# Kernel tuning notes

Measured on AMD Instinct MI355X. Metric: run time of the kernel, lower is better.

Reference implementation:

```python
import math
import jax
import jax.numpy as jnp
from jax import lax
import numpy as np

D_MODEL = 1024
BATCH = 4
SEQ = 8192
DEPTH = 2

GRID_W = 64
CTX_LEN = 256
MLA_HEADS = 8
MLA_Q_RANK = 256
MLA_KV_RANK = 128
MLA_NOPE = 64
MLA_ROPE = 32
MLA_V = 64
MLA_QK = MLA_NOPE + MLA_ROPE
MLA_W = MLA_HEADS * MLA_V
SWA_HEADS = 8
SWA_KV_HEADS = 2
SWA_DIM = 64
SWA_W = SWA_HEADS * SWA_DIM
WINDOW = 128
DIFF_HEADS = 4
DIFF_DIM = 64
DIFF_W = DIFF_HEADS * 2 * DIFF_DIM
D_FF = 4 * D_MODEL
N_MOD = 6
Q_BLOCK = 128
ROPE_BASE = 10000.0
EPS = 1e-6
NEG_INF = -1e30
MLA_SCALE = MLA_QK ** -0.5
SWA_SCALE = SWA_DIM ** -0.5
DIFF_SCALE = DIFF_DIM ** -0.5
IN_SPLITS = (MLA_Q_RANK, MLA_KV_RANK, MLA_ROPE,
             SWA_HEADS * SWA_DIM, SWA_KV_HEADS * SWA_DIM, SWA_KV_HEADS * SWA_DIM,
             DIFF_W, DIFF_W, DIFF_W,
             D_MODEL, D_MODEL, D_MODEL)
IN_COLS = sum(IN_SPLITS)


def rms_norm(x, g):
    xf = x.astype(jnp.float32)
    y = xf * lax.rsqrt(jnp.mean(xf * xf, axis=-1, keepdims=True) + EPS)
    return (y * g.astype(jnp.float32)).astype(x.dtype)


def modulate(x, shift, scale):
    return x * (1.0 + scale) + shift


def axial_rope_tables(n_tokens, rot_dim):
    rows = n_tokens // GRID_W
    row = jnp.repeat(jnp.arange(rows), GRID_W).astype(jnp.float32)
    col = jnp.tile(jnp.arange(GRID_W), rows).astype(jnp.float32)
    half = rot_dim // 2
    freqs = ROPE_BASE ** (-jnp.arange(0, half, 2, dtype=jnp.float32) / half)
    ar = row[:, None] * freqs
    ac = col[:, None] * freqs
    return (jnp.cos(ar), jnp.sin(ar), jnp.cos(ac), jnp.sin(ac))


def _rotate_half(x, cos, sin):
    n = x.shape[-1] // 2
    x1, x2 = x[..., :n], x[..., n:]
    cos = cos[:, None, :].astype(x.dtype)
    sin = sin[:, None, :].astype(x.dtype)
    return jnp.concatenate([x1 * cos - x2 * sin, x2 * cos + x1 * sin], axis=-1)


def axial_rope(x, tab):
    cr, sr, cc, sc = tab
    half = x.shape[-1] // 2
    return jnp.concatenate([_rotate_half(x[..., :half], cr, sr),
                            _rotate_half(x[..., half:], cc, sc)], axis=-1)


def split_columns(proj):
    cuts = np.cumsum(IN_SPLITS)[:-1].tolist()
    return jnp.split(proj, cuts, axis=-1)


def prep_stream(proj, rope_mla, rope_hd, g_q_lora, w_uq, g_kv_lora, w_ukv,
                g_mla_q, g_mla_k, g_swa_q, g_swa_k, g_diff_q, g_diff_k):
    B, L = proj.shape[:2]
    q_lat, kv_lat, k_pe, sq, sk, sv, dq, dk, dv, ga, gb, gc = split_columns(proj)
    mq = (rms_norm(q_lat, g_q_lora) @ w_uq).reshape(B, L, MLA_HEADS, MLA_QK)
    kv = (rms_norm(kv_lat, g_kv_lora) @ w_ukv).reshape(B, L, MLA_HEADS, MLA_NOPE + MLA_V)
    k_pe = jnp.broadcast_to(k_pe[:, :, None, :], (B, L, MLA_HEADS, MLA_ROPE))
    mk = jnp.concatenate([kv[..., :MLA_NOPE], k_pe], axis=-1)
    mv = kv[..., MLA_NOPE:]
    mq = rms_norm(mq, g_mla_q)
    mk = rms_norm(mk, g_mla_k)
    sq = rms_norm(sq.reshape(B, L, SWA_HEADS, SWA_DIM), g_swa_q)
    sk = rms_norm(sk.reshape(B, L, SWA_KV_HEADS, SWA_DIM), g_swa_k)
    sv = sv.reshape(B, L, SWA_KV_HEADS, SWA_DIM)
    dq = rms_norm(dq.reshape(B, L, 2 * DIFF_HEADS, DIFF_DIM), g_diff_q)
    dk = rms_norm(dk.reshape(B, L, 2 * DIFF_HEADS, DIFF_DIM), g_diff_k)
    dv = dv.reshape(B, L, DIFF_HEADS, 2 * DIFF_DIM)
    if rope_mla is not None:
        mq = jnp.concatenate([mq[..., :MLA_NOPE], axial_rope(mq[..., MLA_NOPE:], rope_mla)], axis=-1)
        mk = jnp.concatenate([mk[..., :MLA_NOPE], axial_rope(mk[..., MLA_NOPE:], rope_mla)], axis=-1)
        sq = axial_rope(sq, rope_hd)
        sk = axial_rope(sk, rope_hd)
        dq = axial_rope(dq, rope_hd)
        dk = axial_rope(dk, rope_hd)
    dq = dq.reshape(B, L, DIFF_HEADS, 2, DIFF_DIM)
    dk = dk.reshape(B, L, DIFF_HEADS, 2, DIFF_DIM)
    return {"mla": (mq, mk, mv), "swa": (sq, sk, sv),
            "diff": (dq[..., 0, :], dq[..., 1, :], dk[..., 0, :], dk[..., 1, :], dv),
            "gates": (ga, gb, gc)}


def sweep_query_blocks(fn, qs):
    B, L = qs[0].shape[:2]
    nb = L // Q_BLOCK
    blocks = tuple(jnp.swapaxes(q.reshape((B, nb, Q_BLOCK) + q.shape[2:]), 0, 1) for q in qs)
    out = lax.map(lambda a: fn(a[0], a[1]), (blocks, jnp.arange(nb)))
    return jnp.swapaxes(out, 0, 1).reshape((B, L) + out.shape[3:])


def mla_attend(q, k, v):
    s = jnp.einsum('bqhd,bkhd->bhqk', q, k).astype(jnp.float32) * MLA_SCALE
    p = jax.nn.softmax(s, axis=-1)
    return jnp.einsum('bhqk,bkhd->bqhd', p.astype(v.dtype), v)


def diff_attend(q1, q2, k1, k2, v, lam):
    s1 = jnp.einsum('bqhd,bkhd->bhqk', q1, k1).astype(jnp.float32) * DIFF_SCALE
    s2 = jnp.einsum('bqhd,bkhd->bhqk', q2, k2).astype(jnp.float32) * DIFF_SCALE
    p = jax.nn.softmax(s1, axis=-1) - lam * jax.nn.softmax(s2, axis=-1)
    return jnp.einsum('bhqk,bkhd->bqhd', p.astype(v.dtype), v)


def gqa_sink_attend(q, k, v, sink, valid):
    B, Lq, H, d = q.shape
    kvh = k.shape[2]
    G = H // kvh
    qg = q.reshape(B, Lq, kvh, G, d)
    s = jnp.einsum('bqkgd,bjkd->bkgqj', qg, k).astype(jnp.float32) * SWA_SCALE
    if valid is not None:
        s = jnp.where(valid, s, NEG_INF)
    sink_col = jnp.broadcast_to(sink.astype(jnp.float32).reshape(kvh, G)[None, :, :, None, None],
                                s.shape[:-1] + (1,))
    p = jax.nn.softmax(jnp.concatenate([s, sink_col], axis=-1), axis=-1)[..., :-1]
    o = jnp.einsum('bkgqj,bjkd->bqkgd', p.astype(v.dtype), v)
    return o.reshape(B, Lq, H, d)


def latent_mixers(lat, ctp, sink, lam):
    mq, mk, mv = lat["mla"]
    _, cmk, cmv = ctp["mla"]
    mk_all = jnp.concatenate([cmk, mk], axis=1)
    mv_all = jnp.concatenate([cmv, mv], axis=1)
    y_mla = sweep_query_blocks(lambda qb, b: mla_attend(qb[0], mk_all, mv_all), (mq,))
    sq, sk, sv = lat["swa"]
    _, csk, csv = ctp["swa"]
    L = sq.shape[1]
    n_ctx = csk.shape[1]
    pad = ((0, 0), (Q_BLOCK, Q_BLOCK), (0, 0), (0, 0))
    kp = jnp.pad(sk, pad)
    vp = jnp.pad(sv, pad)

    def swa_block(qb, b):
        start = b * Q_BLOCK
        kw = lax.dynamic_slice_in_dim(kp, start, 3 * Q_BLOCK, axis=1)
        vw = lax.dynamic_slice_in_dim(vp, start, 3 * Q_BLOCK, axis=1)
        qpos = start + jnp.arange(Q_BLOCK)
        kpos = start - Q_BLOCK + jnp.arange(3 * Q_BLOCK)
        win = (jnp.abs(qpos[:, None] - kpos[None, :]) <= WINDOW) & (kpos[None, :] >= 0) & (kpos[None, :] < L)
        valid = jnp.concatenate([jnp.ones((Q_BLOCK, n_ctx), dtype=bool), win], axis=1)
        return gqa_sink_attend(qb[0], jnp.concatenate([csk, kw], axis=1),
                               jnp.concatenate([csv, vw], axis=1), sink, valid)

    y_swa = sweep_query_blocks(swa_block, (sq,))
    q1, q2, k1, k2, dv = lat["diff"]
    _, _, ck1, ck2, cdv = ctp["diff"]
    k1_all = jnp.concatenate([ck1, k1], axis=1)
    k2_all = jnp.concatenate([ck2, k2], axis=1)
    dv_all = jnp.concatenate([cdv, dv], axis=1)
    y_diff = sweep_query_blocks(lambda qb, b: diff_attend(qb[0], qb[1], k1_all, k2_all, dv_all, lam), (q1, q2))
    return y_mla, y_swa, y_diff


def context_mixers(ctp, sink, lam):
    mq, mk, mv = ctp["mla"]
    sq, sk, sv = ctp["swa"]
    q1, q2, k1, k2, dv = ctp["diff"]
    return (mla_attend(mq, mk, mv), gqa_sink_attend(sq, sk, sv, sink, None),
            diff_attend(q1, q2, k1, k2, dv, lam))


def merge_branches(ys, gates, g_diff_sub, lam_init, w_up_mla, w_up_swa, w_up_diff, w_o):
    y_mla, y_swa, y_diff = ys
    ga, gb, gc = gates
    B, L = y_mla.shape[:2]
    y_diff = rms_norm(y_diff, g_diff_sub) * (1.0 - lam_init)
    m = (jax.nn.sigmoid(ga) * (y_mla.reshape(B, L, MLA_W) @ w_up_mla)
         + jax.nn.sigmoid(gb) * (y_swa.reshape(B, L, SWA_W) @ w_up_swa)
         + jax.nn.sigmoid(gc) * (y_diff.reshape(B, L, DIFF_W) @ w_up_diff))
    return m @ w_o


def sq_relu_mlp(h, w_in, w_out):
    return jnp.square(jax.nn.relu(h @ w_in)) @ w_out


def setup_inputs(seed: int = 0) -> dict:
    key = jax.random.key(seed)
    ks = jax.random.split(key, 31)
    f32 = jnp.float32

    def nrm(i, shape, scale):
        return jax.random.normal(ks[i], shape, f32) * scale

    def gain(i, shape):
        return 1.0 + 0.05 * jax.random.normal(ks[i], shape, f32)

    D = D_MODEL
    return {
        "x": nrm(0, (BATCH, SEQ, D), 1.0),
        "c": nrm(1, (BATCH, D), 1.0),
        "ctx": nrm(2, (BATCH, CTX_LEN, D), 1.0),
        "c_ctx": nrm(3, (D,), 1.0),
        "w_mod": nrm(4, (DEPTH, D, N_MOD * D), 0.5 * D ** -0.5),
        "b_mod": nrm(5, (DEPTH, N_MOD * D), 0.01),
        "g_norm_attn": gain(6, (DEPTH, D)),
        "g_norm_mlp": gain(7, (DEPTH, D)),
        "w_in": nrm(8, (DEPTH, D, IN_COLS), D ** -0.5),
        "g_q_lora": gain(9, (DEPTH, MLA_Q_RANK)),
        "w_uq": nrm(10, (DEPTH, MLA_Q_RANK, MLA_HEADS * MLA_QK), MLA_Q_RANK ** -0.5),
        "g_kv_lora": gain(11, (DEPTH, MLA_KV_RANK)),
        "w_ukv": nrm(12, (DEPTH, MLA_KV_RANK, MLA_HEADS * (MLA_NOPE + MLA_V)), MLA_KV_RANK ** -0.5),
        "g_mla_q": gain(13, (DEPTH, MLA_QK)),
        "g_mla_k": gain(14, (DEPTH, MLA_QK)),
        "w_up_mla": nrm(15, (DEPTH, MLA_W, D), MLA_W ** -0.5),
        "g_swa_q": gain(16, (DEPTH, SWA_DIM)),
        "g_swa_k": gain(17, (DEPTH, SWA_DIM)),
        "swa_sink": nrm(18, (DEPTH, SWA_HEADS), 0.5),
        "w_up_swa": nrm(19, (DEPTH, SWA_W, D), SWA_W ** -0.5),
        "g_diff_q": gain(20, (DEPTH, DIFF_DIM)),
        "g_diff_k": gain(21, (DEPTH, DIFF_DIM)),
        "lambda_q1": nrm(22, (DEPTH, DIFF_DIM), 0.1),
        "lambda_k1": nrm(23, (DEPTH, DIFF_DIM), 0.1),
        "lambda_q2": nrm(24, (DEPTH, DIFF_DIM), 0.1),
        "lambda_k2": nrm(25, (DEPTH, DIFF_DIM), 0.1),
        "g_diff_sub": gain(26, (DEPTH, 2 * DIFF_DIM)),
        "w_up_diff": nrm(27, (DEPTH, DIFF_W, D), DIFF_W ** -0.5),
        "w_o": nrm(28, (DEPTH, D, D), D ** -0.5),
        "w_mlp_in": nrm(29, (DEPTH, D, D_FF), D ** -0.5),
        "w_mlp_out": nrm(30, (DEPTH, D_FF, D), D_FF ** -0.5),
    }


def reference(x, c, ctx, c_ctx, w_mod, b_mod, g_norm_attn, g_norm_mlp, w_in,
# ... rest of the reference not shown
```

## Files before the change

### kernel.hip

```cpp
#include <hip/hip_runtime.h>
#include <hip/hip_cooperative_groups.h>
#include <cstdio>
#include <cstdint>
namespace cg = cooperative_groups;

typedef unsigned short bf16_t;
typedef short bf16x8 __attribute__((ext_vector_type(8)));
typedef short s16x4 __attribute__((ext_vector_type(4)));
typedef float f32x16 __attribute__((ext_vector_type(16)));
typedef float f32x4 __attribute__((ext_vector_type(4)));
typedef float f32x2 __attribute__((ext_vector_type(2)));
typedef __bf16 bf16x2_t __attribute__((ext_vector_type(2)));
typedef unsigned u32x2 __attribute__((ext_vector_type(2)));
typedef unsigned u32x4 __attribute__((ext_vector_type(4)));
#define LDS_AS __attribute__((address_space(3)))
#define DI __device__ __forceinline__

constexpr int D = 1024, NB = 4, SEQ = 8192, NCTX = 256;
constexpr int TL = NB * SEQ;
constexpr int TC = NB * NCTX;
constexpr int T = TL + TC;
constexpr int PN = 2720;
constexpr int C_QLAT = 0, C_KVLAT = 256, C_KPE = 384, C_SQ = 416, C_SK = 928, C_SV = 1056, C_DQ = 1184, C_DK = 1696, C_DV = 2208;
constexpr float EPS = 1e-6f;
// ... 190 lines not shown
  for (int t = blockIdx.x; t < 2 * 4240; t += gridDim.x) {
    const int l = t / 4240; int u = t % 4240;
    const float* src; int ld, K; bool is_win = false; size_t doff;
    if (u < 1472) { src = p.w_in + (size_t)l * 1024 * 5792; ld = 5792; K = 1024; is_win = true; doff = W_IN; }
    else if (u < 1520) { u -= 1472; src = p.w_uq + (size_t)l * 256 * 768; ld = 768; K = 256; doff = W_UQ; }
    else if (u < 1552) { u -= 1520; src = p.w_ukv + (size_t)l * 128 * 1024; ld = 1024; K = 128; doff = W_UKV; }
    else if (u < 1680) { u -= 1552; src = p.w_up_mla + (size_t)l * 512 * 1024; ld = 1024; K = 512; doff = W_UPM; }
    else if (u < 1808) { u -= 1680; src = p.w_up_swa + (size_t)l * 512 * 1024; ld = 1024; K = 512; doff = W_UPS; }
    else if (u < 1936) { u -= 1808; src = p.w_up_diff + (size_t)l * 512 * 1024; ld = 1024; K = 512; doff = W_UPD; }
    else if (u < 2192) { u -= 1936; src = p.w_o + (size_t)l * 1024 * 1024; ld = 1024; K = 1024; doff = W_O; }
    else if (u < 3216) { u -= 2192; src = p.w_mlp_in + (size_t)l * 1024 * 4096; ld = 4096; K = 1024; doff = W_M1; }
    else { u -= 3216; src = p.w_mlp_out + (size_t)l * 4096 * 1024; ld = 1024; K = 4096; doff = W_M2; }
    const int nkt = K >> 6, kt = u % nkt, nt = u / nkt;
    conv_tile(src, ld, K, kt * 64, nt * 64, is_win, p.WB + (size_t)l * W_LAYER + doff, tile, dry);
  }
}

DI void norm_phase(const Params& p, int l, int which, int dry) {
  const int tid_ = tidx(), lane = tid_ & 63, wave = tid_ >> 6;
  const float* g = (which == 0 ? p.g_norm_attn : p.g_norm_mlp) + l * 1024;
  const int shoff = which == 0 ? 0 : 3072, scoff = shoff + 1024;
  const int nrows = (which == 1 && l == 1) ? TL : T;
  const bool first = (which == 0 && l == 0);
  const float* px = opq(p.x); const float* pctx = opq(p.ctx); const float* pout = opq((const float*)p.out); const float* pcx = opq((const float*)p.CX);
  const float* slat = first ? px : pout; const float* sctx = first ? pctx : pcx;
  for (int row = blockIdx.x * 8 + wave; row < nrows; row += gridDim.x * 8) {
    const float* xr; int bidx;
    if (row < TL) { xr = slat + (size_t)row * 1024; bidx = row >> 13; }
    else { xr = sctx + (size_t)(row - TL) * 1024; bidx = 4; }
    const float* mod = p.modtab + (size_t)(l * 5 + bidx) * 6144;
    f32x4 v[4]; float ss = 0.f;
#pragma unroll
    for (int i = 0; i < 4; ++i) { v[i] = *(const f32x4*)(xr + i * 256 + lane * 4); ss += v[i][0] * v[i][0] + v[i][1] * v[i][1] + v[i][2] * v[i][2] + v[i][3] * v[i][3]; }
    ss = wave_sum(ss);
    const float rstd = rsqrtf(ss * (1.f / 1024.f) + EPS);
#pragma unroll
    for (int i = 0; i < 4; ++i) {
      const int col = i * 256 + lane * 4;
      const f32x4 gv = *(const f32x4*)(g + col), sh = *(const f32x4*)(mod + shoff + col), sc = *(const f32x4*)(mod + scoff + col);
      float o[4];
#pragma unroll
      for (int j = 0; j < 4; ++j) o[j] = (v[i][j] * rstd * gv[j]) * (1.f + sc[j]) + sh[j];
      u32x2 w = {pk2(o[0], o[1]), pk2(o[2], o[3])};
      if (!dry) *(u32x2*)(p.H + (size_t)row * 1024 + col) = w;
    }
  }
}

constexpr int GST = 49152;
DI void gemm_kloop(const bf16_t* Ag, int lda, int a_kstep, const bf16_t* Bg, int ldb, int nkt, f32x16 (&acc)[2][2], LDS_AS unsigned char* smem) {
  const int tid_ = tidx(), lane = tid_ & 63, wave = tid_ >> 6, h = lane >> 5, wm = wave >> 1, wn = wave & 1;
  unsigned aoff[4], boff[2];
#pragma unroll
  for (int i = 0; i < 4; ++i) {
    const int r = wave * 32 + i * 8 + (lane >> 3), c = (lane & 7) ^ ((r >> 1) & 7);
    aoff[i] = (unsigned)(r * lda + c * 8) * 2u;
  }
#pragma unroll
  for (int i = 0; i < 2; ++i) {
    const int r = wave * 16 + i * 8 + (lane >> 3), c = (lane & 7) ^ ((r >> 1) & 7);
    boff[i] = (unsigned)(r * ldb + c * 8) * 2u;
  }
  const unsigned dstA = (unsigned)__builtin_amdgcn_readfirstlane((int)(lds_u32(smem) + wave * 4096));
  const unsigned dstB = (unsigned)__builtin_amdgcn_readfirstlane((int)(lds_u32(smem) + 32768 + wave * 2048));
  const int swz = (lane >> 1) & 7;
  const int arow = (wm * 64 + (lane & 31)) * 128, brow = 32768 + (wn * 64 + (lane & 31)) * 128;
  asm volatile("s_waitcnt vmcnt(0)" ::: "memory");
  __syncthreads();
  auto issue = [&](int kt, int stg) {
    const char* An = (const char*)(Ag + (size_t)kt * a_kstep); const char* Bn = (const char*)(Bg + (size_t)kt * 64);
#pragma unroll
    for (int i = 0; i < 4; ++i) glds16a(An, aoff[i], dstA + stg * GST + i * 1024);
#pragma unroll
    for (int i = 0; i < 2; ++i) glds16a(Bn, boff[i], dstB + stg * GST + i * 1024);
  };
  issue(0, 0);
  if (nkt > 1) issue(1, 1);
  int st = 0;
#pragma unroll 1
  for (int kt = 0; kt < nkt; ++kt) {
    if (kt + 1 < nkt) asm volatile("s_waitcnt vmcnt(6)" ::: "memory"); else asm volatile("s_waitcnt vmcnt(0)" ::: "memory");
    __builtin_amdgcn_s_barrier();
    asm volatile("" ::: "memory");
    if (kt + 2 < nkt) issue(kt + 2, st >= 1 ? st - 1 : 2);
    LDS_AS unsigned char* sa = smem + st * GST;
#pragma unroll
    for (int s = 0; s < 4; ++s) {
      const int co = ((2 * s + h) ^ swz) << 4;
      const bf16x8 a0 = lds128(sa + arow + co), a1 = lds128(sa + arow + 32 * 128 + co);
      const bf16x8 b0 = lds128(sa + brow + co), b1 = lds128(sa + brow + 32 * 128 + co);
      acc[0][0] = MFMA32(b0, a0, acc[0][0]); acc[0][1] = MFMA32(b1, a0, acc[0][1]);
      acc[1][0] = MFMA32(b0, a1, acc[1][0]); acc[1][1] = MFMA32(b1, a1, acc[1][1]);
    }
    st = (st == 2) ? 0 : st + 1;
  }
}
DI void zero_acc(f32x16 (&acc)[2][2]) {
#pragma unroll
  for (int a = 0; a < 2; ++a)
#pragma unroll
    for (int b = 0; b < 2; ++b)
#pragma unroll
      for (int i = 0; i < 16; ++i) acc[a][b][i] = 0.f;
}
DI void tile_decode(int id, int NT, int& mt, int& nt) { const int per = 4 * NT, g = id / per, w = id % per; mt = g * 4 + (w & 3); nt = w >> 2; }

constexpr int EPW = 17408;
template <int ACT> DI LDS_AS unsigned char* stage_tile(const f32x16 (&acc)[2][2], LDS_AS unsigned char* smem) {
  const int tid_ = tidx(), lane = tid_ & 63, wave = tid_ >> 6, h = lane >> 5;
  __syncthreads();
  LDS_AS unsigned char* reg = smem + wave * EPW;
#pragma unroll
  for (int bi = 0; bi < 2; ++bi)
#pragma unroll
    for (int bj = 0; bj < 2; ++bj)
#pragma unroll
      for (int g = 0; g < 4; ++g) {
        f32x4 v;
#pragma unroll
        for (int j = 0; j < 4; ++j) { v[j] = acc[bi][bj][4 * g + j]; if (ACT == 1) { v[j] = fmaxf(v[j], 0.f); v[j] *= v[j]; } }
        *(LDS_AS f32x4*)(reg + (bi * 32 + (lane & 31)) * 272 + (bj * 32 + 8 * g + 4 * h) * 4) = v;
      }
  return reg;
}
template <int ACT> DI void epi_store_bf16(const f32x16 (&acc)[2][2], bf16_t* dst, int ldc, int row0, int col0, int ncols, LDS_AS unsigned char* smem) {
  LDS_AS unsigned char* reg = stage_tile<ACT>(acc, smem);
  const int tid_ = tidx(), lane = tid_ & 63, wave = tid_ >> 6, wm = wave >> 1, wn = wave & 1;
  const int c = (lane & 7) * 8, col = col0 + wn * 64 + c;
#pragma unroll
  for (int i = 0; i < 8; ++i) {
    const int r = i * 8 + (lane >> 3);
    const f32x4 a = *(LDS_AS f32x4*)(reg + r * 272 + c * 4), b = *(LDS_AS f32x4*)(reg + r * 272 + c * 4 + 16);
    u32x4 w = {pk2(a[0], a[1]), pk2(a[2], a[3]), pk2(b[0], b[1]), pk2(b[2], b[3])};
    if (col < ncols) *(u32x4*)(dst + (size_t)(row0 + wm * 64 + r) * ldc + col) = w;
  }
}
DI void epi_residual(const f32x16 (&acc)[2][2], const float* xin, float* xout, const float* gate, int row0, int col0, LDS_AS unsigned char* smem) {
  LDS_AS unsigned char* reg = stage_tile<0>(acc, smem);
  const int tid_ = tidx(), lane = tid_ & 63, wave = tid_ >> 6, wm = wave >> 1, wn = wave & 1;
  const int c = (lane & 15) * 4, col = col0 + wn * 64 + c;
  const f32x4 gv = *(const f32x4*)(gate + col);
#pragma unroll
  for (int i = 0; i < 16; ++i) {
    const int r = i * 4 + (lane >> 4);
    const size_t off = (size_t)(row0 + wm * 64 + r) * 1024 + col;
    const f32x4 a = *(LDS_AS f32x4*)(reg + r * 272 + c * 4), xi = *(const f32x4*)(xin + off);
    f32x4 o;
#pragma unroll
    for (int j = 0; j < 4; ++j) o[j] = xi[j] + gv[j] * a[j];
    *(f32x4*)(xout + off) = o;
  }
}

DI void phase_gemm_in(const Params& p, int l, LDS_AS unsigned char* smem, int dry) {
  const bf16_t* W = p.WB + (size_t)l * W_LAYER + W_IN;
  const int NT = 22, ntiles = (T / 256) * NT;
  for (int i = blockIdx.x; i < ntiles; i += gridDim.x) {
    int mt, nt; tile_decode(xcd_remap(i, ntiles), NT, mt, nt);
    f32x16 acc[2][2]; zero_acc(acc);
    gemm_kloop(p.H + (size_t)mt * 256 * 1024, 1024, 64, W + (size_t)nt * 128 * 1024, 1024, 16, acc, smem);
    if (!dry) epi_store_bf16<0>(acc, p.PROJ, PN, mt * 256, nt * 128, PN, smem);
  }
}
DI void phase_gemm_mla(const Params& p, int l, LDS_AS unsigned char* smem, int dry) {
  const bf16_t* WQ = p.WB + (size_t)l * W_LAYER + W_UQ; const bf16_t* WK = p.WB + (size_t)l * W_LAYER + W_UKV;
  const int NT = 14, ntiles = (T / 256) * NT;
  for (int i = blockIdx.x; i < ntiles; i += gridDim.x) {
    int mt, nt; tile_decode(xcd_remap(i, ntiles), NT, mt, nt);
    f32x16 acc[2][2]; zero_acc(acc);
    if (nt < 6) {
      gemm_kloop(p.PROJ + (size_t)mt * 256 * PN + C_QLAT, PN, 64, WQ + (size_t)nt * 128 * 256, 256, 4, acc, smem);
      if (!dry) epi_store_bf16<0>(acc, p.MQ, 768, mt * 256, nt * 128, 768, smem);
    } else {
      gemm_kloop(p.PROJ + (size_t)mt * 256 * PN + C_KVLAT, PN, 64, WK + (size_t)(nt - 6) * 128 * 128, 128, 2, acc, smem);
      if (!dry) epi_store_bf16<0>(acc, p.KV, 1024, mt * 256, (nt - 6) * 128, 1024, smem);
    }
  }
}
DI void phase_merge(const Params& p, int l, LDS_AS unsigned char* smem, int dry) {
  const bf16_t* WL = p.WB + (size_t)l * W_LAYER;
  const int NT = 8, MT = (l == 1) ? TL / 256 : T / 256, ntiles = MT * NT;
  bf16_t* M = p.KV;
  for (int i = blockIdx.x; i < ntiles; i += gridDim.x) {
    int mt, nt; tile_decode(xcd_remap(i, ntiles), NT, mt, nt);
    unsigned tp[2][2][8];
#pragma unroll
    for (int a = 0; a < 2; ++a)
#pragma unroll
      for (int b = 0; b < 2; ++b)
#pragma unroll
        for (int e = 0; e < 8; ++e) tp[a][b][e] = 0u;
#pragma unroll 1
    for (int br = 0; br < 3; ++br) {
      unsigned gp[2][2][8];
      {
        f32x16 ag[2][2]; zero_acc(ag);
        gemm_kloop(p.H + (size_t)mt * 256 * 1024, 1024, 64, WL + W_IN + (size_t)(2816 + br * 1024 + nt * 128) * 1024, 1024, 16, ag, smem);
#pragma unroll
        for (int a = 0; a < 2; ++a)
#pragma unroll
          for (int b = 0; b < 2; ++b)
#pragma unroll
            for (int e = 0; e < 8; ++e)
              gp[a][b][e] = pk2(__builtin_amdgcn_rcpf(1.f + __builtin_amdgcn_exp2f(-LOG2E * ag[a][b][2 * e])),
                                __builtin_amdgcn_rcpf(1.f + __builtin_amdgcn_exp2f(-LOG2E * ag[a][b][2 * e + 1])));
      }
      f32x16 ay[2][2]; zero_acc(ay);
      const int lda = (br == 0) ? 768 : PN, kstep = (br == 0) ? 96 : 64;
      const size_t aofs = (br == 0) ? (size_t)T * PN : (size_t)(br == 1 ? C_SQ : C_DQ);
      __builtin_amdgcn_sched_barrier(0);
      gemm_kloop(p.PROJ + aofs + (size_t)mt * 256 * lda, lda, kstep, WL + W_UPM + (size_t)br * 1024 * 512 + (size_t)nt * 128 * 512, 512, 8, ay, smem);
#pragma unroll
      for (int a = 0; a < 2; ++a)
#pragma unroll
        for (int b = 0; b < 2; ++b)
#pragma unroll
          for (int e = 0; e < 8; ++e) {
            const float t0 = __uint_as_float(tp[a][b][e] << 16) + __uint_as_float(gp[a][b][e] << 16) * ay[a][b][2 * e];
            const float t1 = __uint_as_float(tp[a][b][e] & 0xffff0000u) + __uint_as_float(gp[a][b][e] & 0xffff0000u) * ay[a][b][2 * e + 1];
            tp[a][b][e] = pk2(t0, t1);
          }
    }
    if (!dry) {
      f32x16 tot[2][2];
#pragma unroll
      for (int a = 0; a < 2; ++a)
#pragma unroll
        for (int b = 0; b < 2; ++b)
#pragma unroll
          for (int e = 0; e < 8; ++e) { tot[a][b][2 * e] = __uint_as_float(tp[a][b][e] << 16); tot[a][b][2 * e + 1] = __uint_as_float(tp[a][b][e] & 0xffff0000u); }
      epi_store_bf16<0>(tot, M, 1024, mt * 256, nt * 128, 1024, smem);
    }
  }
}
DI void phase_residual_gemm(const Params& p, int l, int which, LDS_AS unsigned char* smem, int dry) {
  const bf16_t* WL = p.WB + (size_t)l * W_LAYER;
  const int NT = 8, MT = (l == 1) ? TL / 256 : T / 256, ntiles = MT * NT;
  const bf16_t* Abase = which == 0 ? (const bf16_t*)opq(p.KV) : (const bf16_t*)opq(p.PROJ);
  const int K = which == 0 ? 1024 : 4096;
  const bf16_t* W = WL + (which == 0 ? W_O : W_M2);
  const bool first = (which == 0 && l == 0);
  const float* px = opq(p.x); const float* pctx = opq(p.ctx); float* pout = opq(p.out); float* pcx = opq(p.CX);
  const float* slat = first ? px : (const float*)pout; const float* sctx = first ? pctx : (const float*)pcx;
  for (int i = blockIdx.x; i < ntiles; i += gridDim.x) {
    int mt, nt; tile_decode(xcd_remap(i, ntiles), NT, mt, nt);
    f32x16 acc[2][2]; zero_acc(acc);
    gemm_kloop(Abase + (size_t)mt * 256 * K, K, 64, W + (size_t)nt * 128 * K, K, K / 64, acc, smem);
    const int row0 = mt * 256;
    const float* xin; float* xout; int bidx, r0;
    if (row0 < TL) { xin = slat; xout = pout; bidx = row0 >> 13; r0 = row0; }
    else { xin = sctx; xout = pcx; bidx = 4; r0 = row0 - TL; }
    const float* gate = p.modtab + (size_t)(l * 5 + bidx) * 6144 + (which == 0 ? 2048 : 5120);
    if (!dry) epi_residual(acc, xin, xout, gate, r0, nt * 128, smem);
  }
}
DI void phase_mlp_in(const Params& p, int l, LDS_AS unsigned char* smem, int dry) {
  const bf16_t* W = p.WB + (size_t)l * W_LAYER + W_M1;
  const int NT = 32, MT = (l == 1) ? TL / 256 : T / 256, ntiles = MT * NT;
  bf16_t* U = p.PROJ;
  for (int i = blockIdx.x; i < ntiles; i += gridDim.x) {
    int mt, nt; tile_decode(xcd_remap(i, ntiles), NT, mt, nt);
    f32x16 acc[2][2]; zero_acc(acc);
    gemm_kloop(p.H + (size_t)mt * 256 * 1024, 1024, 64, W + (size_t)nt * 128 * 1024, 1024, 16, acc, smem);
    if (!dry) epi_store_bf16<1>(acc, U, 4096, mt * 256, nt * 128, 4096, smem);
  }
}

DI unsigned ld_u32(const bf16_t* p) { return *(const unsigned*)p; }
DI void unpack4(u32x2 raw, float (&v)[4]) {
  v[0] = __uint_as_float(raw[0] << 16); v[1] = __uint_as_float(raw[0] & 0xffff0000u); v[2] = __uint_as_float(raw[1] << 16); v[3] = __uint_as_float(raw[1] & 0xffff0000u);
}
DI void phase_prep_a(const Params& p, int l, int dry) {
  const int tid_ = tidx(), lane = tid_ & 63, wave = tid_ >> 6, vsel = lane >> 4, j16 = lane & 15;
  const f32x4 gsq = *(const f32x4*)(p.g_swa_q + l * 64 + 4 * j16), gsk = *(const f32x4*)(p.g_swa_k + l * 64 + 4 * j16);
  const f32x4 gdq = *(const f32x4*)(p.g_diff_q + l * 64 + 4 * j16), gdk = *(const f32x4*)(p.g_diff_k + l * 64 + 4 * j16);
  const f32x4 gql = *(const f32x4*)(p.g_q_lora + l * 256 + lane * 4);
  const f32x2 gkl = *(const f32x2*)(p.g_kv_lora + l * 128 + lane * 2);
  float freq[4];
#pragma unroll
  for (int jj = 0; jj < 4; ++jj) freq[jj] = __builtin_amdgcn_exp2f(-(float)(4 * (j16 & 3) + jj) * (13.287712379549449f / 16.f)) * 0.15915494309189535f;
  const float sgn = ((j16 >> 2) & 1) ? 1.f : -1.f;
  const int stride = gridDim.x * 8;
  for (int row0 = blockIdx.x * 8 + wave; row0 < T; row0 += 2 * stride) {
    u32x2 rq[2], rv[2][7]; unsigned rk[2];
#pragma unroll
    for (int t = 0; t < 2; ++t) {
      const int row = (row0 + t * stride < T) ? row0 + t * stride : row0;
      const bf16_t* base = p.PROJ + (size_t)row * PN;
      rq[t] = *(const u32x2*)(base + C_QLAT + lane * 4);
      rk[t] = ld_u32(base + C_KVLAT + lane * 2);
#pragma unroll
      for (int it = 0; it < 7; ++it) rv[t][it] = *(const u32x2*)(base + C_SQ + 64 * (4 * it + vsel) + 4 * j16);
    }
#pragma unroll
    for (int t = 0; t < 2; ++t) {
      const int row = row0 + t * stride;
      if (row >= T) break;
      bf16_t* base = p.PROJ + (size_t)row * PN;
      const bool islat = row < TL;
      float cs[4], sn[4];
      if (islat) {
        const int tt = row & 8191; const float pos = (float)((j16 >> 3) ? (tt & 63) : (tt >> 6));
#pragma unroll
        for (int jj = 0; jj < 4; ++jj) { const float rev = pos * freq[jj]; cs[jj] = __builtin_amdgcn_cosf(rev); sn[jj] = __builtin_amdgcn_sinf(rev); }
      } else {
#pragma unroll
        for (int jj = 0; jj < 4; ++jj) { cs[jj] = 1.f; sn[jj] = 0.f; }
      }
      {
        float v[4]; unpack4(rq[t], v);
        const float ss = wave_sum(v[0] * v[0] + v[1] * v[1] + v[2] * v[2] + v[3] * v[3]);
        const float rstd = rsqrtf(ss * (1.f / 256.f) + EPS);
        u32x2 w = {pk2(v[0] * rstd * gql[0], v[1] * rstd * gql[1]), pk2(v[2] * rstd * gql[2], v[3] * rstd * gql[3])};
        if (!dry) *(u32x2*)(base + C_QLAT + lane * 4) = w;
      }
      {
        const float v0 = __uint_as_float(rk[t] << 16), v1 = __uint_as_float(rk[t] & 0xffff0000u);
        const float ss = wave_sum(v0 * v0 + v1 * v1);
        const float rstd = rsqrtf(ss * (1.f / 128.f) + EPS);
        if (!dry) *(unsigned*)(base + C_KVLAT + lane * 2) = pk2(v0 * rstd * gkl[0], v1 * rstd * gkl[1]);
      }
#pragma unroll
      for (int it = 0; it < 7; ++it) {
        const f32x4 g = (it < 2) ? gsq : (it == 2 ? gsk : (it < 5 ? gdq : gdk));
        const float sc = (it < 2 || it == 3 || it == 4) ? 0.125f * LOG2E : 1.f;
        float v[4]; unpack4(rv[t][it], v);
        float ss = v[0] * v[0] + v[1] * v[1] + v[2] * v[2] + v[3] * v[3];
        ss += __shfl_xor(ss, 8); ss += __shfl_xor(ss, 4); ss += __shfl_xor(ss, 2); ss += __shfl_xor(ss, 1);
        const float rstd = rsqrtf(ss * (1.f / 64.f) + EPS);
        float y[4];
#pragma unroll
        for (int jj = 0; jj < 4; ++jj) {
          const float yy = v[jj] * rstd * g[jj];
          const float pr = __shfl_xor(yy, 4);
          y[jj] = (yy * cs[jj] + sgn * pr * sn[jj]) * sc;
        }
        u32x2 w = {pk2(y[0], y[1]), pk2(y[2], y[3])};
        if (!dry && (it != 2 || vsel < 2)) *(u32x2*)(base + C_SQ + 64 * (4 * it + vsel) + 4 * j16) = w;
      }
    }
  }
}
DI void phase_prep_c(const Params& p, int l, int dry) {
  const int tid_ = tidx(), lane = tid_ & 63, wave = tid_ >> 6, hd = lane >> 3, sub = lane & 7;
  f32x4 gq[3], gk[3];
#pragma unroll
  for (int i = 0; i < 3; ++i) { gq[i] = *(const f32x4*)(p.g_mla_q + l * 96 + 32 * i + 4 * sub); gk[i] = *(const f32x4*)(p.g_mla_k + l * 96 + 32 * i + 4 * sub); }
  float freq[4];
#pragma unroll
  for (int jj = 0; jj < 4; ++jj) freq[jj] = __builtin_amdgcn_exp2f(-(float)(4 * (sub & 1) + jj) * (13.287712379549449f / 8.f)) * 0.15915494309189535f;
  const float sgn = ((sub >> 1) & 1) ? 1.f : -1.f;
  const float qs = 0.10206207261596575f * LOG2E;
  const int stride = gridDim.x * 8;
  for (int row0 = blockIdx.x * 8 + wave; row0 < T; row0 += 2 * stride) {
    u32x2 rq[2][3], rkv[2][2], rpe[2];
#pragma unroll
    for (int t = 0; t < 2; ++t) {
      const int row = (row0 + t * stride < T) ? row0 + t * stride : row0;
#pragma unroll
      for (int i = 0; i < 3; ++i) rq[t][i] = *(const u32x2*)(p.MQ + (size_t)row * 768 + hd * 96 + 32 * i + 4 * sub);
#pragma unroll
      for (int i = 0; i < 2; ++i) rkv[t][i] = *(const u32x2*)(p.KV + (size_t)row * 1024 + hd * 128 + 32 * i + 4 * sub);
      rpe[t] = *(const u32x2*)(p.PROJ + (size_t)row * PN + C_KPE + 4 * sub);
    }
#pragma unroll
    for (int t = 0; t < 2; ++t) {
      const int row = row0 + t * stride;
      if (row >= T) break;
      const bool islat = row < TL;
      float cs[4], sn[4];
      if (islat) {
        const int tt = row & 8191; const float pos = (float)((sub >> 2) ? (tt & 63) : (tt >> 6));
#pragma unroll
        for (int jj = 0; jj < 4; ++jj) { const float rev = pos * freq[jj]; cs[jj] = __builtin_amdgcn_cosf(rev); sn[jj] = __builtin_amdgcn_sinf(rev); }
      } else {
#pragma unroll
        for (int jj = 0; jj < 4; ++jj) { cs[jj] = 1.f; sn[jj] = 0.f; }
      }
#pragma unroll
      for (int qk = 0; qk < 2; ++qk) {
        float v[3][4];
        if (qk == 0) { unpack4(rq[t][0], v[0]); unpack4(rq[t][1], v[1]); unpack4(rq[t][2], v[2]); }
        else { unpack4(rkv[t][0], v[0]); unpack4(rkv[t][1], v[1]); unpack4(rpe[t], v[2]); }
        float ss = 0.f;
#pragma unroll
        for (int i = 0; i < 3; ++i)
#pragma unroll
          for (int jj = 0; jj < 4; ++jj) ss += v[i][jj] * v[i][jj];
        ss += __shfl_xor(ss, 4); ss += __shfl_xor(ss, 2); ss += __shfl_xor(ss, 1);
        const float rstd = rsqrtf(ss * (1.f / 96.f) + EPS);
        const float osc = (qk == 0) ? qs : 1.f;
        u32x2 w[3];
#pragma unroll
        for (int i = 0; i < 3; ++i) {
          float y[4];
#pragma unroll
          for (int jj = 0; jj < 4; ++jj) {
            const float gg = (qk == 0) ? gq[i][jj] : gk[i][jj];
            float yy = v[i][jj] * rstd * gg;
            if (i == 2) { const float pr = __shfl_xor(yy, 2); yy = yy * cs[jj] + sgn * pr * sn[jj]; }
            y[jj] = yy * osc;
          }
          w[i][0] = pk2(y[0], y[1]); w[i][1] = pk2(y[2], y[3]);
        }
        bf16_t* dst = (qk == 0 ? p.MQ : p.KM) + (size_t)row * 768 + hd * 96 + 4 * sub;
        if (!dry) {
#pragma unroll
          for (int i = 0; i < 3; ++i) *(u32x2*)(dst + 32 * i) = w[i];
        }
      }
    }
  }
}

struct AttnArgs {
  const bf16_t* q; int qpitch;
  const bf16_t* k; int kpitch;
// ... 371 lines not shown
```

Measured before the change: 7.599 ms.

## Switch dense GEMM phases to 256x256 tiles with double-buffered LDS k-loop

Adds a new GEMM k-loop that computes 256x256 output tiles per block, with eight waves each holding a 128x64 accumulator. It double-buffers LDS stages and issues the next k-tile's global-to-LDS loads before computing on the current one. The input projection, MLA up-projection, MLP-in and residual GEMMs switch to these larger tiles to raise arithmetic intensity and cut redundant operand loads. The context residual tiles are handled separately with the old 256x128 path by the last blocks. This doubles accumulator register use and LDS footprint, which may lower occupancy, and it pads the 2720-column projection with a column guard.

```diff
diff --git a/kernel.hip b/kernel.hip
--- a/kernel.hip
+++ b/kernel.hip
@@ -366,28 +366,135 @@
   }
 }
 
+constexpr int G2ST = 65536;
+DI void gemm_kloop2(const bf16_t* Ag, int lda, const bf16_t* Bg, int ldb, int nkt  , f32x16 (&acc)[4][2], LDS_AS unsigned char* smem) {
+  const int tid_ = tidx(), lane = tid_ & 63, wave = tid_ >> 6, h = lane >> 5, wm = wave >> 2, wn = wave & 3;
+  unsigned aoff[4], boff[4];
+#pragma unroll
+  for (int i = 0; i < 4; ++i) {
+    const int r = wave * 32 + i * 8 + (lane >> 3), c = (lane & 7) ^ ((r >> 1) & 7);
+    aoff[i] = (unsigned)(r * lda + c * 8) * 2u; boff[i] = (unsigned)(r * ldb + c * 8) * 2u;
+  }
+  const unsigned dstA = (unsigned)__builtin_amdgcn_readfirstlane((int)(lds_u32(smem) + wave * 4096));
+  const unsigned dstB = dstA + 32768;
+  const int swz = (lane >> 1) & 7;
+  const int arow = (wm * 128 + (lane & 31)) * 128, brow = 32768 + (wn * 64 + (lane & 31)) * 128;
+  asm volatile("s_waitcnt vmcnt(0)" ::: "memory");
+  __syncthreads();
+  auto issue = [&](int kt, int stg) {
+    const char* An = (const char*)(Ag + (size_t)kt * 64); const char* Bn = (const char*)(Bg + (size_t)kt * 64);
+#pragma unroll
+    for (int i = 0; i < 4; ++i) glds16a(An, aoff[i], dstA + stg * G2ST + i * 1024);
+#pragma unroll
+    for (int i = 0; i < 4; ++i) glds16a(Bn, boff[i], dstB + stg * G2ST + i * 1024);
+  };
+  issue(0, 0);
+#pragma unroll 1
+  for (int kt = 0; kt < nkt; ++kt) {
+    asm volatile("s_waitcnt vmcnt(0)" ::: "memory");
+    __builtin_amdgcn_s_barrier();
+    asm volatile("" ::: "memory");
+    if (kt + 1 < nkt) issue(kt + 1, (kt + 1) & 1);
+    LDS_AS unsigned char* sa = smem + (kt & 1) * G2ST;
+#pragma unroll
+    for (int s = 0; s < 4; ++s) {
+      const int co = ((2 * s + h) ^ swz) << 4;
+      bf16x8 fa[4], fb[2];
+#pragma unroll
+      for (int bi = 0; bi < 4; ++bi) fa[bi] = lds128(sa + arow + bi * 32 * 128 + co);
+#pragma unroll
+      for (int bj = 0; bj < 2; ++bj) fb[bj] = lds128(sa + brow + bj * 32 * 128 + co);
+#pragma unroll
+      for (int bi = 0; bi < 4; ++bi)
+#pragma unroll
+        for (int bj = 0; bj < 2; ++bj) acc[bi][bj] = MFMA32(fb[bj], fa[bi], acc[bi][bj]);
+    }
+  }
+}
+DI void zero_acc2(f32x16 (&acc)[4][2]) {
+#pragma unroll
+  for (int a = 0; a < 4; ++a)
+#pragma unroll
+    for (int b = 0; b < 2; ++b)
+#pragma unroll
+      for (int i = 0; i < 16; ++i) acc[a][b][i] = 0.f;
+}
+template <int ACT, int HF> DI void stage_half(const f32x16 (&acc)[4][2], LDS_AS unsigned char* reg, int lane, int h) {
+#pragma unroll
+  for (int bi = 0; bi < 2; ++bi)
+#pragma unroll
+    for (int bj = 0; bj < 2; ++bj)
+#pragma unroll
+      for (int g = 0; g < 4; ++g) {
+        f32x4 v;
+#pragma unroll
+        for (int j = 0; j < 4; ++j) { v[j] = acc[2 * HF + bi][bj][4 * g + j]; if (ACT == 1) { v[j] = fmaxf(v[j], 0.f); v[j] *= v[j]; } }
+        *(LDS_AS f32x4*)(reg + (bi * 32 + (lane & 31)) * 272 + (bj * 32 + 8 * g + 4 * h) * 4) = v;
+      }
+}
+template <int ACT, int HF> DI void epi2_half_bf16(const f32x16 (&acc)[4][2], bf16_t* dst, int ldc, int row0, int col0, int ncols, LDS_AS unsigned char* smem) {
+  const int tid_ = tidx(), lane = tid_ & 63, wave = tid_ >> 6, h = lane >> 5, wm = wave >> 2, wn = wave & 3;
+  LDS_AS unsigned char* reg = smem + wave * EPW;
+  stage_half<ACT, HF>(acc, reg, lane, h);
+  const int c = (lane & 7) * 8, col = col0 + wn * 64 + c;
+#pragma unroll
+  for (int i = 0; i < 8; ++i) {
+    const int r = i * 8 + (lane >> 3);
+    const f32x4 a = *(LDS_AS f32x4*)(reg + r * 272 + c * 4), b = *(LDS_AS f32x4*)(reg + r * 272 + c * 4 + 16);
+    u32x4 w = {pk2(a[0], a[1]), pk2(a[2], a[3]), pk2(b[0], b[1]), pk2(b[2], b[3])};
+    if (col < ncols) *(u32x4*)(dst + (size_t)(row0 + wm * 128 + HF * 64 + r) * ldc + col) = w;
+  }
+}
+template <int ACT> DI void epi2_store_bf16(const f32x16 (&acc)[4][2], bf16_t* dst, int ldc, int row0, int col0, int ncols, LDS_AS unsigned char* smem) {
+  __syncthreads();
+  epi2_half_bf16<ACT, 0>(acc, dst, ldc, row0, col0, ncols, smem);
+  epi2_half_bf16<ACT, 1>(acc, dst, ldc, row0, col0, ncols, smem);
+}
+template <int HF> DI void epi2_half_residual(const f32x16 (&acc)[4][2], const float* xin, float* xout, const float* gate, int row0, int col0, LDS_AS unsigned char* smem) {
+  const int tid_ = tidx(), lane = tid_ & 63, wave = tid_ >> 6, h = lane >> 5, wm = wave >> 2, wn = wave & 3;
+  LDS_AS unsigned char* reg = smem + wave * EPW;
+  stage_half<0, HF>(acc, reg, lane, h);
+  const int c = (lane & 15) * 4, col = col0 + wn * 64 + c;
+  const f32x4 gv = *(const f32x4*)(gate + col);
+#pragma unroll
+  for (int i = 0; i < 16; ++i) {
+    const int r = i * 4 + (lane >> 4);
+    const size_t off = (size_t)(row0 + wm * 128 + HF * 64 + r) * 1024 + col;
+    const f32x4 a = *(LDS_AS f32x4*)(reg + r * 272 + c * 4), xi = *(const f32x4*)(xin + off);
+    f32x4 o;
+#pragma unroll
+    for (int j = 0; j < 4; ++j) o[j] = xi[j] + gv[j] * a[j];
+    *(f32x4*)(xout + off) = o;
+  }
+}
+DI void epi2_residual(const f32x16 (&acc)[4][2], const float* xin, float* xout, const float* gate, int row0, int col0, LDS_AS unsigned char* smem) {
+  __syncthreads();
+  epi2_half_residual<0>(acc, xin, xout, gate, row0, col0, smem);
+  epi2_half_residual<1>(acc, xin, xout, gate, row0, col0, smem);
+}
+
 DI void phase_gemm_in(const Params& p, int l, LDS_AS unsigned char* smem, int dry) {
   const bf16_t* W = p.WB + (size_t)l * W_LAYER + W_IN;
-  const int NT = 22, ntiles = (T / 256) * NT;
+  const int NT = 11, ntiles = (T / 256) * NT;
   for (int i = blockIdx.x; i < ntiles; i += gridDim.x) {
     int mt, nt; tile_decode(xcd_remap(i, ntiles), NT, mt, nt);
-    f32x16 acc[2][2]; zero_acc(acc);
-    gemm_kloop(p.H + (size_t)mt * 256 * 1024, 1024, 64, W + (size_t)nt * 128 * 1024, 1024, 16, acc, smem);
-    if (!dry) epi_store_bf16<0>(acc, p.PROJ, PN, mt * 256, nt * 128, PN, smem);
+    f32x16 acc[4][2]; zero_acc2(acc);
+    gemm_kloop2(p.H + (size_t)mt * 256 * 1024, 1024, W + (size_t)nt * 256 * 1024, 1024, 16, acc, smem);
+    if (!dry) epi2_store_bf16<0>(acc, p.PROJ, PN, mt * 256, nt * 256, PN, smem);
   }
 }
 DI void phase_gemm_mla(const Params& p, int l, LDS_AS unsigned char* smem, int dry) {
   const bf16_t* WQ = p.WB + (size_t)l * W_LAYER + W_UQ; const bf16_t* WK = p.WB + (size_t)l * W_LAYER + W_UKV;
-  const int NT = 14, ntiles = (T / 256) * NT;
+  const int NT = 7, ntiles = (T / 256) * NT;
   for (int i = blockIdx.x; i < ntiles; i += gridDim.x) {
     int mt, nt; tile_decode(xcd_remap(i, ntiles), NT, mt, nt);
-    f32x16 acc[2][2]; zero_acc(acc);
-    if (nt < 6) {
-      gemm_kloop(p.PROJ + (size_t)mt * 256 * PN + C_QLAT, PN, 64, WQ + (size_t)nt * 128 * 256, 256, 4, acc, smem);
-      if (!dry) epi_store_bf16<0>(acc, p.MQ, 768, mt * 256, nt * 128, 768, smem);
+    f32x16 acc[4][2]; zero_acc2(acc);
+    if (nt < 3) {
+      gemm_kloop2(p.PROJ + (size_t)mt * 256 * PN + C_QLAT, PN, WQ + (size_t)nt * 256 * 256, 256, 4, acc, smem);
+      if (!dry) epi2_store_bf16<0>(acc, p.MQ, 768, mt * 256, nt * 256, 768, smem);
     } else {
-      gemm_kloop(p.PROJ + (size_t)mt * 256 * PN + C_KVLAT, PN, 64, WK + (size_t)(nt - 6) * 128 * 128, 128, 2, acc, smem);
-      if (!dry) epi_store_bf16<0>(acc, p.KV, 1024, mt * 256, (nt - 6) * 128, 1024, smem);
+      gemm_kloop2(p.PROJ + (size_t)mt * 256 * PN + C_KVLAT, PN, WK + (size_t)(nt - 3) * 256 * 128, 128, 2, acc, smem);
+      if (!dry) epi2_store_bf16<0>(acc, p.KV, 1024, mt * 256, (nt - 3) * 256, 1024, smem);
     }
   }
 }
@@ -449,34 +556,42 @@
 }
 DI void phase_residual_gemm(const Params& p, int l, int which, LDS_AS unsigned char* smem, int dry) {
   const bf16_t* WL = p.WB + (size_t)l * W_LAYER;
-  const int NT = 8, MT = (l == 1) ? TL / 256 : T / 256, ntiles = MT * NT;
   const bf16_t* Abase = which == 0 ? (const bf16_t*)opq(p.KV) : (const bf16_t*)opq(p.PROJ);
   const int K = which == 0 ? 1024 : 4096;
   const bf16_t* W = WL + (which == 0 ? W_O : W_M2);
   const bool first = (which == 0 && l == 0);
   const float* px = opq(p.x); const float* pctx = opq(p.ctx); float* pout = opq(p.out); float* pcx = opq(p.CX);
   const float* slat = first ? px : (const float*)pout; const float* sctx = first ? pctx : (const float*)pcx;
-  for (int i = blockIdx.x; i < ntiles; i += gridDim.x) {
-    int mt, nt; tile_decode(xcd_remap(i, ntiles), NT, mt, nt);
-    f32x16 acc[2][2]; zero_acc(acc);
-    gemm_kloop(Abase + (size_t)mt * 256 * K, K, 64, W + (size_t)nt * 128 * K, K, K / 64, acc, smem);
-    const int row0 = mt * 256;
-    const float* xin; float* xout; int bidx, r0;
-    if (row0 < TL) { xin = slat; xout = pout; bidx = row0 >> 13; r0 = row0; }
-    else { xin = sctx; xout = pcx; bidx = 4; r0 = row0 - TL; }
-    const float* gate = p.modtab + (size_t)(l * 5 + bidx) * 6144 + (which == 0 ? 2048 : 5120);
-    if (!dry) epi_residual(acc, xin, xout, gate, r0, nt * 128, smem);
+  const float* gofs = p.modtab + (size_t)(l * 5) * 6144 + (which == 0 ? 2048 : 5120);
+  {
+    const int NT = 4, ntiles = (TL / 256) * NT;
+    for (int i = blockIdx.x; i < ntiles; i += gridDim.x) {
+      int mt, nt; tile_decode(xcd_remap(i, ntiles), NT, mt, nt);
+      f32x16 acc[4][2]; zero_acc2(acc);
+      gemm_kloop2(Abase + (size_t)mt * 256 * K, K, W + (size_t)nt * 256 * K, K, K / 64, acc, smem);
+      const int row0 = mt * 256;
+      if (!dry) epi2_residual(acc, slat, pout, gofs + (size_t)(row0 >> 13) * 6144, row0, nt * 256, smem);
+    }
+  }
+  if (l == 0) {
+    const int i = (int)gridDim.x - 1 - (int)blockIdx.x;
+    if (i < 32) {
+      const int mt = TL / 256 + (i & 3), nt = i >> 2;
+      f32x16 acc[2][2]; zero_acc(acc);
+      gemm_kloop(Abase + (size_t)mt * 256 * K, K, 64, W + (size_t)nt * 128 * K, K, K / 64, acc, smem);
+      if (!dry) epi_residual(acc, sctx, pcx, gofs + (size_t)4 * 6144, mt * 256 - TL, nt * 128, smem);
+    }
   }
 }
 DI void phase_mlp_in(const Params& p, int l, LDS_AS unsigned char* smem, int dry) {
   const bf16_t* W = p.WB + (size_t)l * W_LAYER + W_M1;
-  const int NT = 32, MT = (l == 1) ? TL / 256 : T / 256, ntiles = MT * NT;
+  const int NT = 16, MT = (l == 1) ? TL / 256 : T / 256, ntiles = MT * NT;
   bf16_t* U = p.PROJ;
   for (int i = blockIdx.x; i < ntiles; i += gridDim.x) {
     int mt, nt; tile_decode(xcd_remap(i, ntiles), NT, mt, nt);
-    f32x16 acc[2][2]; zero_acc(acc);
-    gemm_kloop(p.H + (size_t)mt * 256 * 1024, 1024, 64, W + (size_t)nt * 128 * 1024, 1024, 16, acc, smem);
-    if (!dry) epi_store_bf16<1>(acc, U, 4096, mt * 256, nt * 128, 4096, smem);
+    f32x16 acc[4][2]; zero_acc2(acc);
+    gemm_kloop2(p.H + (size_t)mt * 256 * 1024, 1024, W + (size_t)nt * 256 * 1024, 1024, 16, acc, smem);
+    if (!dry) epi2_store_bf16<1>(acc, U, 4096, mt * 256, nt * 256, 4096, smem);
   }
 }
 
```

New measurement: 7.347 ms. -3.3%, faster.
